# Optimization experiments

Measured on AMD Instinct MI355X. Metric: run time of the kernel, lower is better.

Reference implementation:

```python
"""Hybrid diffusion / flow-matching backbone block over latent tokens (DEPTH layers).

Inputs:  x (BATCH, SEQ, D_MODEL) noisy latent tokens on a GRID_W-wide grid,
         c (BATCH, D_MODEL) conditioning vector, ctx (BATCH, CTX_LEN, D_MODEL)
         context tokens (un-noised prefix of the same trunk), c_ctx (D_MODEL,)
         learned modulation vector for context tokens, plus per-layer weights
         stacked along a leading DEPTH axis.
Output:  (BATCH, SEQ, D_MODEL) latent stream after the final RMSNorm.

Per layer: macaron half-step SwiGLU FFN -> parallel token mixers
(short gated conv | chunked spatial-gating MLP | differential attention |
Conformer conv module) on one normalised input, each branch projected to
D_MODEL, merged by per-branch per-channel sigmoid gates, one output projection
-> macaron half-step SwiGLU FFN. Every sub-layer: RMSNorm, adaLN shift/scale,
gated residual add.
"""
import jax
import jax.numpy as jnp
from jax import lax
import numpy as np

D_MODEL = 1024
BATCH = 4
SEQ = 4096
DEPTH = 2

GRID_W = 64
CTX_LEN = 256
EPS = 1e-6
N_MOD = 9
D_FF = 2816

CONV_A_W = 256
CONV_A_K = 3
SGU_W = 256
SGU_GROUPS = 4
SGU_GROUP_W = SGU_W // SGU_GROUPS
CHUNK = 128
DA_HEADS = 4
DA_HEAD_DIM = 64
DA_W = DA_HEADS * 2 * DA_HEAD_DIM
ROPE_BASE = 10000.0
ROPE_NF = DA_HEAD_DIM // 4
Q_BLOCK = 128
CONF_W = 256
CONF_K = 31
N_BRANCH = 4

A_OFF = 0
B_OFF = A_OFF + 3 * CONV_A_W
Q_OFF = B_OFF + 2 * SGU_W
K_OFF = Q_OFF + DA_W
V_OFF = K_OFF + DA_W
D_OFF = V_OFF + DA_W
G_OFF = D_OFF + 2 * CONF_W
IN_COLS = G_OFF + N_BRANCH * D_MODEL


def rmsnorm(x, g):
    xf = x.astype(jnp.float32)
    y = xf * lax.rsqrt(jnp.mean(xf * xf, axis=-1, keepdims=True) + EPS)
    return (y * g.astype(jnp.float32)).astype(x.dtype)


def layernorm_plain(x):
    xf = x.astype(jnp.float32)
    mu = jnp.mean(xf, axis=-1, keepdims=True)
    var = jnp.mean(jnp.square(xf - mu), axis=-1, keepdims=True)
    return ((xf - mu) * lax.rsqrt(var + EPS)).astype(x.dtype)


def layernorm_affine(x, g, b):
    return (layernorm_plain(x) * g + b).astype(x.dtype)


def modulated_norm(x, g, shift, scale):
    return rmsnorm(x, g) * (1 + scale) + shift


def swiglu(h, w1, w3, w2):
    return (jax.nn.silu(h @ w1) * (h @ w3)) @ w2


def dwconv_centred(x, w):
    k = w.shape[0]
    return lax.conv_general_dilated(
        x, w[:, None, :].astype(x.dtype), window_strides=(1,),
        padding=[(k // 2, k // 2)], dimension_numbers=("NWC", "WIO", "NWC"),
        feature_group_count=x.shape[-1])


def axial_rope_tables(n_tokens):
    n_rows = n_tokens // GRID_W
    row = jnp.repeat(jnp.arange(n_rows, dtype=jnp.float32), GRID_W)
    col = jnp.tile(jnp.arange(GRID_W, dtype=jnp.float32), n_rows)
    inv = ROPE_BASE ** (-jnp.arange(ROPE_NF, dtype=jnp.float32) / ROPE_NF)
    ang = jnp.stack([row[:, None] * inv, col[:, None] * inv], axis=1)
    ang = ang[:, None, None]
    return jnp.cos(ang), jnp.sin(ang)


def apply_rope(x, cos, sin):
    xs = x.reshape(x.shape[:-1] + (2, 2, ROPE_NF))
    x1, x2 = xs[..., 0, :], xs[..., 1, :]
    cos, sin = cos.astype(x.dtype), sin.astype(x.dtype)
    out = jnp.stack([x1 * cos - x2 * sin, x2 * cos + x1 * sin], axis=-2)
    return out.reshape(x.shape)


def heads_qk(p):
    return p.reshape(p.shape[:2] + (DA_HEADS, 2, DA_HEAD_DIM))


def heads_v(p):
    return p.reshape(p.shape[:2] + (DA_HEADS, 2 * DA_HEAD_DIM))


def diff_attend(q, k, v, lam):
    s = jnp.einsum("bqhmd,bkhmd->bmhqk", q, k).astype(jnp.float32) * (DA_HEAD_DIM ** -0.5)
    p = jax.nn.softmax(s, axis=-1)
    a = p[:, 0] - lam * p[:, 1]
    return jnp.einsum("bhqk,bkhe->bqhe", a.astype(v.dtype), v)


def diff_attn_out(o, subln_g, lam_init, w_c_out):
    o = rmsnorm(o, subln_g) * (1 - lam_init)
    return o.reshape(o.shape[:2] + (DA_W,)) @ w_c_out


def short_conv_branch(p, conv_w, w_out):
    bg, cg, xin = jnp.split(p[..., A_OFF:B_OFF], 3, axis=-1)
    return (bg * dwconv_centred(cg * xin, conv_w)) @ w_out


def sgu_branch(p, w_s, b_s, w_out):
    z = jax.nn.gelu(p[..., B_OFF:Q_OFF])
    u, v = jnp.split(z, 2, axis=-1)
    v = layernorm_plain(v)
    bsz, t = v.shape[:2]
    vc = v.reshape(bsz, t // CHUNK, CHUNK, SGU_GROUPS, SGU_GROUP_W)
    s = jnp.einsum("gpq,bnqgc->bnpgc", w_s, vc) + b_s.T[:, :, None]
    return (u * s.reshape(bsz, t, SGU_W)) @ w_out


def conformer_conv_branch(p, dw, db, ln_g, ln_b, w_out):
    z = p[..., D_OFF:G_OFF]
    h = z[..., :CONF_W] * jax.nn.sigmoid(z[..., CONF_W:])
    h = dwconv_centred(h, dw) + db
    h = jax.nn.silu(layernorm_affine(h, ln_g, ln_b))
    return h @ w_out


def mix_stream(p, yc, conv_a_w, w_a_out, sgu_w, sgu_b, w_b_out,
               conf_dw, conf_db, conf_ln_g, conf_ln_b, w_d_out, w_o):
    ya = short_conv_branch(p, conv_a_w, w_a_out)
    yb = sgu_branch(p, sgu_w, sgu_b, w_b_out)
    yd = conformer_conv_branch(p, conf_dw, conf_db, conf_ln_g, conf_ln_b, w_d_out)
    g = jax.nn.sigmoid(p[..., G_OFF:]).reshape(p.shape[:2] + (N_BRANCH, D_MODEL))
    merged = g[:, :, 0] * ya + g[:, :, 1] * yb + g[:, :, 2] * yc + g[:, :, 3] * yd
    return merged @ w_o


def setup_inputs(seed: int = 0) -> dict:
    key = jax.random.key(seed)
    ks = iter(jax.random.split(key, 32))

    def nrm(shape, scale):
        return scale * jax.random.normal(next(ks), shape, jnp.float32)

    L, D = DEPTH, D_MODEL
    return {
        "x": nrm((BATCH, SEQ, D), 1.0),
        "c": nrm((BATCH, D), 1.0),
        "ctx": nrm((BATCH, CTX_LEN, D), 1.0),
        "c_ctx": nrm((D,), 1.0),
        "w_ada": nrm((L, D, N_MOD * D), 0.5 * D ** -0.5),
        "b_ada": nrm((L, N_MOD * D), 0.02),
        "norm_g": 1.0 + nrm((L, 3, D), 0.02),
        "ffn1_w1": nrm((L, D, D_FF), D ** -0.5),
        "ffn1_w3": nrm((L, D, D_FF), D ** -0.5),
        "ffn1_w2": nrm((L, D_FF, D), D_FF ** -0.5),
        "ffn2_w1": nrm((L, D, D_FF), D ** -0.5),
        "ffn2_w3": nrm((L, D, D_FF), D ** -0.5),
        "ffn2_w2": nrm((L, D_FF, D), D_FF ** -0.5),
        "w_in": nrm((L, D, IN_COLS), D ** -0.5),
        "conv_a_w": nrm((L, CONV_A_K, CONV_A_W), CONV_A_K ** -0.5),
        "w_a_out": nrm((L, CONV_A_W, D), CONV_A_W ** -0.5),
        "sgu_w": nrm((L, SGU_GROUPS, CHUNK, CHUNK), CHUNK ** -0.5),
        "sgu_b": nrm((L, SGU_GROUPS, CHUNK), 0.02),
        "w_b_out": nrm((L, SGU_W, D), SGU_W ** -0.5),
        "lam_p": nrm((L, 4, DA_HEAD_DIM), 0.1),
        "subln_g": 1.0 + nrm((L, 2 * DA_HEAD_DIM), 0.02),
        "w_c_out": nrm((L, DA_W, D), DA_W ** -0.5),
        "conf_dw": nrm((L, CONF_K, CONF_W), CONF_K ** -0.5),
        "conf_db": nrm((L, CONF_W), 0.02),
        "conf_ln_g": 1.0 + nrm((L, CONF_W), 0.02),
        "conf_ln_b": nrm((L, CONF_W), 0.02),
        "w_d_out": nrm((L, CONF_W, D), CONF_W ** -0.5),
        "w_o": nrm((L, D, D), D ** -0.5),
        "final_g": 1.0 + nrm((D,), 0.02),
    }


def reference(x, c, ctx, c_ctx, w_ada, b_ada, norm_g, ffn1_w1, ffn1_w3, ffn1_w2,
              ffn2_w1, ffn2_w3, ffn2_w2, w_in, conv_a_w, w_a_out, sgu_w, sgu_b,
              w_b_out, lam_p, subln_g, w_c_out, conf_dw, conf_db, conf_ln_g,
              conf_ln_b, w_d_out, w_o, final_g):
    bsz, n_tok = x.shape[:2]
    n_blk = n_tok // Q_BLOCK
    cos, sin = axial_rope_tables(n_tok)
    sc = jax.nn.silu(c)[:, None, :]
    scc = jax.nn.silu(c_ctx)[None, None, :]
    for l in range(DEPTH):
        last = l == DEPTH - 1
        mx = jnp.split(sc @ w_ada[l] + b_ada[l], N_MOD, axis=-1)
        mc = jnp.split(scc @ w_ada[l] + b_ada[l], N_MOD, axis=-1)
        lam_init = 0.8 - 0.6 * float(np.exp(-0.3 * l))
        lp = lam_p[l].astype(jnp.float32)
        lam = jnp.exp(jnp.sum(lp[0] * lp[1])) - jnp.exp(jnp.sum(lp[2] * lp[3])) + lam_init
        ffn1 = (ffn1_w1[l], ffn1_w3[l], ffn1_w2[l])
        ffn2 = (ffn2_w1[l], ffn2_w3[l], ffn2_w2[l])
        lw = (conv_a_w[l], w_a_out[l], sgu_w[l], sgu_b[l], w_b_out[l],
              conf_dw[l], conf_db[l], conf_ln_g[l], conf_ln_b[l], w_d_out[l], w_o[l])

        x = x + 0.5 * mx[2] * swiglu(modulated_norm(x, norm_g[l, 0], mx[0], mx[1]), *ffn1)
        ctx = ctx + 0.5 * mc[2] * swiglu(modulated_norm(ctx, norm_g[l, 0], mc[0], mc[1]), *ffn1)

        hx = modulated_norm(x, norm_g[l, 1], mx[3], mx[4])
        hc = modulated_norm(ctx, norm_g[l, 1], mc[3], mc[4])
        px = hx @ w_in[l]
        if last:
            pc_kv = hc @ w_in[l][:, K_OFF:D_OFF]
            kc, vc = heads_qk(pc_kv[..., :DA_W]), heads_v(pc_kv[..., DA_W:])
        else:
            pc = hc @ w_in[l]
            qc = heads_qk(pc[..., Q_OFF:K_OFF])
            kc = heads_qk(pc[..., K_OFF:V_OFF])
            vc = heads_v(pc[..., V_OFF:D_OFF])
        qx = apply_rope(heads_qk(px[..., Q_OFF:K_OFF]), cos, sin)
        kx = apply_rope(heads_qk(px[..., K_OFF:V_OFF]), cos, sin)
        vx = heads_v(px[..., V_OFF:D_OFF])
        k_all = jnp.concatenate([kx, kc], axis=1)
        v_all = jnp.concatenate([vx, vc], axis=1)
        qb = jnp.moveaxis(qx.reshape((bsz, n_blk, Q_BLOCK) + qx.shape[2:]), 1, 0)
        ob = lax.map(lambda qi: diff_attend(qi, k_all, v_all, lam), qb)
        ox = jnp.moveaxis(ob, 0, 1).reshape((bsz, n_tok) + ob.shape[3:])
        yc_x = diff_attn_out(ox, subln_g[l], lam_init, w_c_out[l])
        x = x + mx[5] * mix_stream(px, yc_x, *lw)

        x = x + 0.5 * mx[8] * swiglu(modulated_norm(x, norm_g[l, 2], mx[6], mx[7]), *ffn2)

        if not last:
            oc = diff_attend(qc, kc, vc, lam)
            yc_c = diff_attn_out(oc, subln_g[l], lam_init, w_c_out[l])
            ctx = ctx + mc[5] * mix_stream(pc, yc_c, *lw)
            ctx = ctx + 0.5 * mc[8] * swiglu(modulated_norm(ctx, norm_g[l, 2], mc[6], mc[7]), *ffn2)

    return rmsnorm(x, final_g)
```

## Files before the change

kernel.hip:

```cpp
#include <hip/hip_runtime.h>
#include <hip/hip_cooperative_groups.h>
#include <hip/hip_bf16.h>
#include <cstdio>
#include <cstdint>
#include <cmath>
namespace cg = cooperative_groups;
__device__ __forceinline__ int tid_now() { int t = threadIdx.x; asm volatile("" : "+v"(t)); return t; }
#ifndef MK_PER_PHASE
#define MK_PER_PHASE 0
#endif
#ifndef MK_NPH
#define MK_NPH 24
#endif
#ifndef MK_BRMASK
#define MK_BRMASK 15
#endif
#ifndef MK_REP_PH
#define MK_REP_PH -1
#endif
#ifndef MK_REP_ATTN
#define MK_REP_ATTN 1
#endif
namespace pg8 {
#define PG8_LAS __attribute__((address_space(3)))
// ... 444 lines not shown
    VRD(0); SBAR(); float sacc=(P0[0]+P0[1]); \
    GAPA(C0=__builtin_amdgcn_mfma_f32_32x32x16_bf16(kf[0],qr[0],negm,0,0,0), P0[2],P0[3],P0[4],P0[5],     pw0[0]=PKW(P0,0), pw0[1]=PKW(P0,2), pw0); \
    VRD(4); SBAR(); GAPA(C1=__builtin_amdgcn_mfma_f32_32x32x16_bf16(kf[1],qr[0],negm,0,0,0), P0[6],P0[7],P0[8],P0[9],     pw0[2]=PKW(P0,4), pw0[3]=PKW(P0,6), pw0); \
    VRD(1); SBAR(); GAPA(C0=__builtin_amdgcn_mfma_f32_32x32x16_bf16(kf[2],qr[1],C0,0,0,0),   P0[10],P0[11],P0[12],P0[13], pw1[0]=PKW(P0,8), pw1[1]=PKW(P0,10), pw1); \
    VRD(5); SBAR(); GAPA(C1=__builtin_amdgcn_mfma_f32_32x32x16_bf16(kf[3],qr[1],C1,0,0,0),   P0[14],P0[15],P1[0],P1[1],   pw1[2]=PKW(P0,12),pw1[3]=PKW(P0,14), pw1); \
    VRD(2); SBAR(); GAPA(C0=__builtin_amdgcn_mfma_f32_32x32x16_bf16(kf[4],qr[2],C0,0,0,0),   P1[2],P1[3],P1[4],P1[5],     pw2[0]=PKW(P1,0), pw2[1]=PKW(P1,2), pw2); \
    VRD(6); SBAR(); GAPA(C1=__builtin_amdgcn_mfma_f32_32x32x16_bf16(kf[5],qr[2],C1,0,0,0),   P1[6],P1[7],P1[8],P1[9],     pw2[2]=PKW(P1,4), pw2[3]=PKW(P1,6), pw2); \
    VRD(3); SBAR(); GAPA(C0=__builtin_amdgcn_mfma_f32_32x32x16_bf16(kf[6],qr[3],C0,0,0,0),   P1[10],P1[11],P1[12],P1[13], pw3[0]=PKW(P1,8), pw3[1]=PKW(P1,10), pw3); \
    VRD(7); SBAR(); GAPA(C1=__builtin_amdgcn_mfma_f32_32x32x16_bf16(kf[7],qr[3],C1,0,0,0),   P1[14],P1[15],0.f,0.f,       pw3[2]=PKW(P1,12),pw3[3]=PKW(P1,14), pw3); \
    l_reg+=sacc; \
    if(GK){DMA_K((t)+3,sl_cur);} if(GV){DMA_V((t)+1,sl_next);} \
    CMASK(C0,C1,t); \
    { float a=MX3(C0[0],C0[1],C1[0]),b=MX3(C0[2],C0[3],C1[1]); a=MX3(a,C1[2],C1[3]); \
      _Pragma("unroll") for(int r=4;r<16;r+=4){a=MX3(a,C0[r],C0[r+1]);b=MX3(b,C0[r+2],C0[r+3]);a=MX3(a,C1[r],C1[r+1]);b=MX3(b,C1[r+2],C1[r+3]);} \
      float rm=__builtin_fmaxf(a,b); { auto rr=__builtin_amdgcn_permlane32_swap(__float_as_uint(rm),__float_as_uint(rm),false,false); rm=__builtin_fmaxf(__uint_as_float(rr[0]),__uint_as_float(rr[1])); } \
      resc=false; \
      if(__builtin_expect(__any(rm>(float)THRL),0)){ const float dl=__builtin_fmaxf(rm,0.f); mhat+=dl; \
        _Pragma("unroll") for(int r=0;r<16;++r){C0[r]-=dl;C1[r]-=dl;} \
        _Pragma("unroll") for(int r=0;r<16;++r)negm[r]=-mhat; asm volatile("":"+v"(negm)); \
        const float f=__builtin_amdgcn_exp2f(-dl); l_reg*=f; if(hi==0)wsf[r32]=f; resc=true; } } \
    SBAR(); \
    GAPB(o[0]=__builtin_amdgcn_mfma_f32_32x32x16_bf16(PAF(0),VFR(0),o[0],0,0,0), C0,0); \
    GAPB(o[1]=__builtin_amdgcn_mfma_f32_32x32x16_bf16(PAF(0),VFR(4),o[1],0,0,0), C0,4); \
    KRD(GL,0); GAPB(o[0]=__builtin_amdgcn_mfma_f32_32x32x16_bf16(PAF(1),VFR(1),o[0],0,0,0), C0,8); \
    KRD(GL,1); GAPB(o[1]=__builtin_amdgcn_mfma_f32_32x32x16_bf16(PAF(1),VFR(5),o[1],0,0,0), C0,12); \
    KRD(GL,2); GAPB(o[0]=__builtin_amdgcn_mfma_f32_32x32x16_bf16(PAF(2),VFR(2),o[0],0,0,0), C1,0); \
    KRD(GL,3); GAPB(o[1]=__builtin_amdgcn_mfma_f32_32x32x16_bf16(PAF(2),VFR(6),o[1],0,0,0), C1,4); \
    GAPB(o[0]=__builtin_amdgcn_mfma_f32_32x32x16_bf16(PAF(3),VFR(3),o[0],0,0,0), C1,8); \
    GAPB(o[1]=__builtin_amdgcn_mfma_f32_32x32x16_bf16(PAF(3),VFR(7),o[1],0,0,0), C1,12); \
    }while(0)
  int t=1;
  #undef CMASK
  #define CMASK(P0,P1,t) do{}while(0)
  for(;t+5<NT;t+=2){
    STEP(pB0,pB1,pA0,pA1,t,true,true,true);     WAIT_BAR(2); RESC(); ROT();
    STEP(pA0,pA1,pB0,pB1,t+1,true,true,true);   WAIT_BAR(2); RESC(); ROT();
  }
  #undef CMASK
  #define CMASK(P0,P1,t) do{}while(0)
  #define ENDW(tt) do{ if((tt)+3<NT){WAIT_BAR(2);} else if((tt)+2<NT){WAIT_BAR(1);} else {WAIT_BAR(0);} }while(0)
  for(;t+1<NT;t+=2){
    STEP(pB0,pB1,pA0,pA1,t,(t+3<NT),(t+1<NT),(t+1<NT));       ENDW(t);   RESC(); ROT();
    STEP(pA0,pA1,pB0,pB1,t+1,(t+4<NT),(t+2<NT),(t+2<NT));     ENDW(t+1); RESC(); ROT();
  }
  STEP(pB0,pB1,pA0,pA1,NT-1,false,false,false); RESC();
  { float sacc=pB0[0]+pB0[1]; _Pragma("unroll") for(int r=2;r<16;++r)sacc+=pB0[r]; _Pragma("unroll") for(int r=0;r<16;++r)sacc+=pB1[r]; l_reg+=sacc;
    pw0=(u32x4){PKW(pB0,0),PKW(pB0,2),PKW(pB0,4),PKW(pB0,6)};pw1=(u32x4){PKW(pB0,8),PKW(pB0,10),PKW(pB0,12),PKW(pB0,14)};pw2=(u32x4){PKW(pB1,0),PKW(pB1,2),PKW(pB1,4),PKW(pB1,6)};pw3=(u32x4){PKW(pB1,8),PKW(pB1,10),PKW(pB1,12),PKW(pB1,14)};
    SBAR(); pv(o,vb0+sl_cur,PAF(0),PAF(1),PAF(2),PAF(3)); }
  #undef PKW
  #undef PAF
  #undef VFR
  #undef PIN
  #undef MX3
  #undef GAPA
  #undef GAPB
  #undef EX
  #undef VRD
  #undef KRD
  #undef STEP
  #undef ENDW
  {auto rr=__builtin_amdgcn_permlane32_swap(__float_as_uint(l_reg),__float_as_uint(l_reg),false,false);l_reg=__uint_as_float(rr[0])+__uint_as_float(rr[1]);}
  if(hi==0)wsf[32+r32]=l_reg;asm volatile("s_waitcnt lgkmcnt(0)":::"memory");
  float rli[16];
  #pragma unroll
  for(int r=0;r<16;++r)rli[r]=__builtin_amdgcn_rcpf(wsf[32+crow(r,hi)]);
  bf16*Ow=Ou+(long)(wid*QBLK)*OP;
  { bf16*stg=(bf16*)(shm+LDS_OST)+wid*2048;
    #pragma unroll
    for(int r=0;r<16;++r){const int orow=crow(r,hi);
      #pragma unroll
      for(int d0=0;d0<2;++d0)stg[orow*64+d0*32+r32]=__float2bfloat16(o[d0][r]*rli[r]);}
    asm volatile("s_waitcnt lgkmcnt(0)":::"memory");
    #pragma unroll
    for(int i=0;i<4;++i){const int row=i*8+(lane>>3),ch=lane&7; const u32x4 v=*(const u32x4*)(stg+row*64+ch*8); ATTN_STORE16(Ow+(long)row*OP+ch*8,v);} }
  asm volatile("s_waitcnt lgkmcnt(0)\n\ts_barrier":::"memory");
  #undef DMA_K
  #undef KROW
  #undef DMA_V
  #undef CMASK
  #undef START
  #undef RESC
  #undef ROT
}
constexpr int ATTN_LDS_BYTES=LDS_BYTES;
#undef SBAR
#undef WAIT_BAR
}

#define LAS __attribute__((address_space(3)))
typedef unsigned short bf16;
typedef float f32x4 __attribute__((ext_vector_type(4)));
typedef unsigned u32x4 __attribute__((ext_vector_type(4)));
typedef unsigned u32x2 __attribute__((ext_vector_type(2)));
using pg8::cvt_pk_bf16; using pg8::bf_lo; using pg8::bf_hi; using pg8::fsigmoid; using pg8::fsilu;

constexpr int NWAVES = 8, NTHR = 512;
constexpr int DM = 1024, NX = 16384, NCTX = 1024, MT = NX + NCTX, SEQ = 4096, CTXL = 256, FF = 2816, PXW = 3328, MODW = 9216, INC = 7424;
constexpr int A_OFF = 0, B_OFF = 768, Q_OFF = 1280, K_OFF = 1792, V_OFF = 2304, D_OFF = 2816, G_OFF = 3328;
constexpr float EPS = 1e-6f;
constexpr float C2 = 0.125f * 1.4426950408889634f;
constexpr int LDS_BYTES = 147456;

constexpr size_t MiB = 1u << 20;
constexpr size_t WS_MOD = 0;
constexpr size_t WS_ROPE = 512 * 1024;
constexpr size_t WS_LAM = WS_ROPE + 16384;
constexpr size_t WS_BAR = 640 * 1024;
constexpr size_t WS_W = 1 * MiB;
constexpr size_t LW_UP1 = 0, LW_DN1 = LW_UP1 + (size_t)5632 * 1024, LW_UP2 = LW_DN1 + (size_t)1024 * 2816, LW_DN2 = LW_UP2 + (size_t)5632 * 1024,
                 LW_WIN = LW_DN2 + (size_t)1024 * 2816, LW_AO = LW_WIN + (size_t)INC * 1024, LW_BO = LW_AO + 262144, LW_DO = LW_BO + 262144,
                 LW_CO = LW_DO + 262144, LW_O = LW_CO + 524288, LW_TOTAL = LW_O + 1048576;
static_assert(LW_TOTAL * 2 == 52 * MiB, "weights per layer");
constexpr size_t WS_HN = 105 * MiB;
constexpr size_t WS_PX = 139 * MiB;
constexpr size_t WS_OB = 250 * MiB;
constexpr size_t WS_GS = 284 * MiB;
constexpr size_t WS_ACTD = 316 * MiB;
constexpr size_t WS_CTX = 325 * MiB;
constexpr size_t WS_MGP = 329 * MiB;
constexpr size_t WS_END = 337 * MiB;
constexpr size_t WS_PART = WS_GS;
static_assert(WS_HN + (size_t)MT * 1024 * 2 <= WS_PX && WS_PX + (size_t)MT * PXW * 2 <= WS_OB && WS_OB + (size_t)MT * 1024 * 2 <= WS_GS && WS_ACTD + (size_t)MT * 256 * 2 <= WS_CTX, "ws map");

#define GAS __attribute__((address_space(1)))
#define XB_TMO      128
#define XB_XCNT(j)  (256  + 64 * (j))
#define XB_XSUB(j)  (1280 + 64 * (j))
#define XB_XGEN(j)  (2304 + 64 * (j))
#define XB_TOP      3328
#define XB_TOPGEN   3392
#define XCD_BAR_WORDS 3456
#define XB_SPIN_CAP (1u << 18)

__device__ __forceinline__ unsigned xb_ld(unsigned* p)              { return __hip_atomic_load(p, __ATOMIC_RELAXED, __HIP_MEMORY_SCOPE_AGENT); }
__device__ __forceinline__ unsigned xb_add(unsigned* p, unsigned v) { return __hip_atomic_fetch_add(p, v, __ATOMIC_RELAXED, __HIP_MEMORY_SCOPE_AGENT); }
__device__ __forceinline__ unsigned xb_xcc_id() { return (unsigned)__builtin_amdgcn_s_getreg((3 << 11) | 20) & 0xFu; }
#define XB_SPIN(cond, bar) do { unsigned _sp = 0; while (cond) { __builtin_amdgcn_s_sleep(1); \
    if ((++_sp & 255u) == 0u) { if (xb_ld(&(bar)[XB_TMO])) break; if (_sp > XB_SPIN_CAP) { atomicAdd(&(bar)[XB_TMO], 1u); break; } } } } while (0)

struct XcdBarrier {
    unsigned* bar; unsigned x;
    volatile LAS unsigned* st;
};

__device__ __forceinline__ XcdBarrier xcd_barrier_post(unsigned* bar, volatile LAS unsigned* st) {
    XcdBarrier b; b.bar = bar; b.x = xb_xcc_id(); b.st = st;
    if (threadIdx.x == 0) (void)xb_add(&bar[XB_XCNT(b.x)], 1u);
    return b;
}
__device__ __forceinline__ void xcd_barrier_complete(unsigned* bar, unsigned x, unsigned& nloc, unsigned& nx) {
    const unsigned G = gridDim.x * gridDim.y * gridDim.z;
    unsigned sum, cnt, mine, sp = 0u;
    for (;;) {
        sum = 0u; cnt = 0u; mine = 0u;
#pragma unroll
        for (unsigned j = 0; j < 16; ++j) { const unsigned c = xb_ld(&bar[XB_XCNT(j)]); sum += c; cnt += (c > 0u) ? 1u : 0u; mine = (j == x) ? c : mine; }
        if (sum == G) break;
        __builtin_amdgcn_s_sleep(1);
        if ((++sp & 255u) == 0u) { if (xb_ld(&bar[XB_TMO])) break; if (sp > XB_SPIN_CAP) { atomicAdd(&bar[XB_TMO], 1u); break; } }
    }
    nloc = mine > 0u ? mine : 1u; nx = cnt > 0u ? cnt : 1u;
}

__device__ __forceinline__ void xcd_barrier(const XcdBarrier& b) {
    asm volatile("s_waitcnt vmcnt(0)" ::: "memory");
    __syncthreads();
// ... 257 lines not shown
#pragma unroll
        for (int ks = 0; ks < 4; ++ks) {
            const f32x4 w0 = *(const f32x4*)(wrow + 32 * ks), w1 = *(const f32x4*)(wrow + 32 * ks + 4);
            u32x4 aw; aw.x = cvt_pk_bf16(w0.x, w0.y); aw.y = cvt_pk_bf16(w0.z, w0.w); aw.z = cvt_pk_bf16(w1.x, w1.y); aw.w = cvt_pk_bf16(w1.z, w1.w);
            const pg8::bf16x8 a = __builtin_bit_cast(pg8::bf16x8, aw);
#pragma unroll
            for (int nt = 0; nt < 4; ++nt) { const pg8::bf16x8 b = *(const LAS pg8::bf16x8*)(vt + (16 * nt + l15) * 136 + 32 * ks + 8 * quad);
                acc[nt] = __builtin_amdgcn_mfma_f32_16x16x32_bf16(a, b, acc[nt], 0, 0, 0); }
        }
#pragma unroll
        for (int i = 0; i < 4; ++i) { const int p = 16 * wave + quad * 4 + i; const float bias = pp->in[17][(l * 4 + g) * 128 + p];
            bf16* up = PX + (size_t)(ch * 128 + p) * PXW + 768 + g * 64 + l15;
#pragma unroll
            for (int nt = 0; nt < 4; ++nt) { const float uv = __uint_as_float((unsigned)up[16 * nt] << 16); up[16 * nt] = (bf16)(cvt_pk_bf16(uv * (acc[nt][i] + bias), 0.f) & 0xffffu); } }
        __syncthreads();
    }
}

__device__ __forceinline__ void branch_d(KP pp, int l, int nrows, unsigned char* lds_g, int tid, int lane, int wave, int vcu, int G) {
    const bf16* PX = (const bf16*)(pp->ws + WS_PX); bf16* AD = (bf16*)(pp->ws + WS_ACTD);
    LAS float* hs = (LAS float*)lds_g;
    LAS float* cv = (LAS float*)(lds_g + 65536);
    const float* dw = pp->in[22] + l * 31 * 256; const float* db = pp->in[23] + l * 256; const float* lg = pp->in[24] + l * 256; const float* lb = pp->in[25] + l * 256;
    const int nunits = nrows / 32;
    for (int ut = G - 1 - vcu; ut < nunits; ut += G) {
        const int R0 = ut * 32; int b0, b1; batch_bounds(R0, b0, b1);
        for (int it = tid; it < 62 * 32; it += NTHR) { const int rr = it >> 5, c0 = (it & 31) * 8; const int r = R0 - 15 + rr;
            float h[8];
            if (r >= b0 && r < b1) { float z0[8], z1[8]; unpack8(*(const u32x4*)(PX + (size_t)r * PXW + D_OFF + c0), z0); unpack8(*(const u32x4*)(PX + (size_t)r * PXW + D_OFF + 256 + c0), z1);
#pragma unroll
                for (int i = 0; i < 8; ++i) h[i] = z0[i] * fsigmoid(z1[i]); }
            else {
#pragma unroll
                for (int i = 0; i < 8; ++i) h[i] = 0.f; }
            *(LAS f32x4*)(hs + rr * 256 + c0) = (f32x4){h[0], h[1], h[2], h[3]}; *(LAS f32x4*)(hs + rr * 256 + c0 + 4) = (f32x4){h[4], h[5], h[6], h[7]}; }
        __syncthreads();
        { const int c = tid & 255, half = tid >> 8; const float bias = db[c];
            float o[16];
#pragma unroll
            for (int i = 0; i < 16; ++i) o[i] = bias;
#pragma unroll
            for (int k = 0; k < 31; ++k) { const float w = dw[k * 256 + c];
#pragma unroll
                for (int i = 0; i < 16; ++i) o[i] += w * hs[(half * 16 + i + k) * 256 + c]; }
#pragma unroll
            for (int i = 0; i < 16; ++i) cv[(half * 16 + i) * 256 + c] = o[i]; }
        __syncthreads();
#pragma unroll
        for (int i = 0; i < 4; ++i) { const int rr = wave * 4 + i; const f32x4 v = *(const LAS f32x4*)(cv + rr * 256 + 4 * lane);
            const float mean = wave_sum((v.x + v.y) + (v.z + v.w)) * (1.0f / 256.0f); const f32x4 d = v - mean;
            const float var = wave_sum((d.x * d.x + d.y * d.y) + (d.z * d.z + d.w * d.w)) * (1.0f / 256.0f); const float rstd = 1.0f / sqrtf(var + EPS);
            const f32x4 gg = *(const f32x4*)(lg + 4 * lane), bb = *(const f32x4*)(lb + 4 * lane); const f32x4 y = d * rstd * gg + bb;
            u32x2 w; w.x = cvt_pk_bf16(fsilu(y.x), fsilu(y.y)); w.y = cvt_pk_bf16(fsilu(y.z), fsilu(y.w));
            *(u32x2*)(AD + (size_t)(R0 + rr) * 256 + 4 * lane) = w; }
        __syncthreads();
    }
}

__device__ __forceinline__ void act_c(KP pp, int l, int r0, int h, int tid) {
    const bf16* OB = (const bf16*)(pp->ws + WS_OB); bf16* PX = (bf16*)(pp->ws + WS_PX); const float* LAM = (const float*)(pp->ws + WS_LAM) + l * 2;
    const float lam = LAM[0], oml = LAM[1]; const float* sg = pp->in[20] + l * 128;
    const int sub = tid & 15; f32x4 g0 = *(const f32x4*)(sg + sub * 8), g1 = *(const f32x4*)(sg + sub * 8 + 4);
#pragma unroll
    for (int it = 0; it < 8; ++it) { const int r = r0 + it * 32 + (tid >> 4);
        float a[8], b[8], o[8]; unpack8(*(const u32x4*)(OB + (size_t)r * 1024 + h * 256 + sub * 8), a); unpack8(*(const u32x4*)(OB + (size_t)r * 1024 + h * 256 + 128 + sub * 8), b);
        float s2 = 0.f;
#pragma unroll
        for (int i = 0; i < 8; ++i) { o[i] = a[i] - lam * b[i]; s2 += o[i] * o[i]; }
        s2 += __shfl_xor(s2, 1); s2 += __shfl_xor(s2, 2); s2 += __shfl_xor(s2, 4); s2 += __shfl_xor(s2, 8);
        const float rs = oml / sqrtf(s2 * (1.0f / 128.0f) + EPS);
        o[0] *= rs * g0.x; o[1] *= rs * g0.y; o[2] *= rs * g0.z; o[3] *= rs * g0.w; o[4] *= rs * g1.x; o[5] *= rs * g1.y; o[6] *= rs * g1.z; o[7] *= rs * g1.w;
        *(u32x4*)(PX + (size_t)r * PXW + Q_OFF + h * 128 + sub * 8) = pack8(o); }
}

__device__ __forceinline__ void attn_mix_phase(KP pp, int l, unsigned char* lds_g, int tid, int lane, int wave, int vcu, int G) {
    using abf = attn_body::bf16;
    const abf* PX = (const abf*)(pp->ws + WS_PX); abf* OB = (abf*)(pp->ws + WS_OB);
    const int njobs = 256 + ((l == 0) ? 16 : 0);
    for (int j = vcu; j < njobs; j += G) {
        int b, h, r0, krow0, ntm, krow1, NT;
        if (j < 256) { const int bh = j >> 4, qb = j & 15; b = bh >> 2; h = bh & 3; r0 = b * SEQ + qb * 256; krow0 = b * SEQ; ntm = 64; krow1 = NX + b * CTXL; NT = 68; }
        else { const int w = j - 256; b = w >> 2; h = w & 3; r0 = NX + b * CTXL; krow0 = r0; ntm = 4; krow1 = r0; NT = 4; }
#pragma unroll 1
        for (int me_ = 0; me_ < 4 * MK_REP_ATTN; ++me_) { const int me = me_ & 3; const int m = me >> 1, e = me & 1;
            attn_body::attn_unit<8>(PX + (size_t)r0 * PXW + Q_OFF + h * 128 + m * 64, PX + K_OFF + h * 128 + m * 64, PX + V_OFF + h * 128 + e * 64,
                                    OB + (size_t)r0 * 1024 + h * 256 + m * 128 + e * 64, krow0, ntm, krow1, NT, (char*)lds_g); }
        __threadfence(); __syncthreads(); __builtin_amdgcn_fence(__ATOMIC_ACQUIRE, "agent");
        act_c(pp, l, r0, h, tid);
        __syncthreads();
    }
    const int nrows = (l == 0) ? MT : NX;
    branch_a(pp, l, nrows, vcu * NTHR + tid, G * NTHR);
    branch_b(pp, l, nrows, lds_g, tid, vcu, G);
    branch_d(pp, l, nrows, lds_g, tid, lane, wave, vcu, G);
}

__global__ void __launch_bounds__(NTHR, 2) mega_fwd(Params p) {
    extern __shared__ __attribute__((aligned(16))) unsigned char lds[];
    cg::grid_group grid = cg::this_grid();
    KP pk = (KP)__builtin_amdgcn_kernarg_segment_ptr();
    const int ph_lo = pk->ph_lo, ph_hi = pk->ph_hi;
    volatile LAS unsigned* bst = (volatile LAS unsigned*)((LAS unsigned char*)lds + 131072 + 64);
    if (threadIdx.x < 2) bst[threadIdx.x] = 0u;
    __syncthreads();
    XcdBarrier xbar = xcd_barrier_post((unsigned*)(pk->ws + WS_BAR), bst);
    for (int pi = ph_lo; pi < ph_hi; ++pi) {
        const int ph = (MK_REP_PH >= 0 && pi > MK_REP_PH) ? pi - 1 : pi;
        KP pp = pk; asm volatile("" : "+s"(pp));
        const int tid = tid_now(), lane = tid & 63, wave = __builtin_amdgcn_readfirstlane(tid >> 6);
        const int G = gridDim.x; int bx = blockIdx.x; asm volatile("" : "+s"(bx)); const int vcu = (G % 8 == 0) ? (bx % 8) * (G / 8) + bx / 8 : bx;
        const int gw = vcu * NWAVES + wave, NGW = G * NWAVES;
        pg8::LdsPtr ldsp = (pg8::LdsPtr)lds;
        if (ph == 0) prologue(pp, lds, tid, lane, wave, vcu, G);
        else if (ph == 23) final_norm(pp, lane, gw, NGW);
        else {
            const int l = (ph - 1) / 11, s = (ph - 1) % 11;
            bf16* HN = (bf16*)(pp->ws + WS_HN); bf16* PX = (bf16*)(pp->ws + WS_PX); bf16* MG = (bf16*)(pp->ws + WS_OB);
            const bf16* WB = (const bf16*)(pp->ws + WS_W) + (size_t)l * LW_TOTAL;
            if (s == 0 || s == 3 || s == 8) norm_phase(pp, l, s == 0 ? 0 : (s == 3 ? 1 : 2), lane, gw, NGW);
            else if (s == 1 || s == 9) {
                const int Mrows = (l == 1 && s == 9) ? NX : MT;
                pg8::Gemm g{HN, WB + (s == 1 ? LW_UP1 : LW_UP2), 1024, 1024, 1024}; pg8::StaticOrder S; S.init(Mrows, 5632, G, bx);
                pg8::EpiSwiGLU E{PX};
                pg8::gemm_phase<pg8::EpiSwiGLU, pg8::StaticOrder, true, true>(ldsp, g, S, E);
            } else if (s == 2 || s == 7 || s == 10) {
                const bool first = (l == 0 && s == 2); const bool ctxrows = !(l == 1 && s != 2);
                float* CTX = (float*)(pp->ws + WS_CTX); const float* MOD = (const float*)(pp->ws + WS_MOD) + (size_t)l * 5 * MODW;
                const bf16* A = (s == 7) ? MG : PX; const int lda = (s == 7) ? 1024 : FF; const int K = lda;
                const bf16* W = WB + (s == 2 ? LW_DN1 : (s == 7 ? LW_O : LW_DN2));
                { pg8::Gemm g{A, W, lda, K, K}; pg8::StaticOrder S; S.init(NX, 1024, G, bx);
                  pg8::EpiRes E{first ? pp->in[0] : pp->out, CTX, pp->out, CTX, MOD + (s == 2 ? 2 : (s == 7 ? 5 : 8)) * 1024, (s == 7) ? 1.0f : 0.5f};
                  pg8::gemm_phase<pg8::EpiRes, pg8::StaticOrder, true, true>(ldsp, g, S, E); }
                if (ctxrows && (bx & 1) == 1) {
                    KP pq = pk; asm volatile("" : "+s"(pq));
                    const int j = bx >> 1, ut = j >> 3, sp = j & 7;
                    pg8::OneUnit S1{pg8::Unit{64 + (ut >> 2), ut & 3}};
                    const bf16* WB2 = (const bf16*)(pq->ws + WS_W) + (size_t)l * LW_TOTAL; float* PT = (float*)(pq->ws + WS_PART) + (size_t)sp * 1048576;
                    const bf16* A2; const bf16* W2; int ld2, kc;
                    if (s == 7) { const int kh = (sp & 1) * 512;
                        A2 = (const bf16*)(pq->ws + WS_MGP) + (size_t)(sp >> 1) * 1048576 - (size_t)NX * 1024 + kh; W2 = WB2 + LW_O + kh; ld2 = 1024; kc = 512;
                    } else { const int k0 = (sp < 6) ? sp * 384 : 2304 + (sp - 6) * 256;
                        A2 = (const bf16*)(pq->ws + WS_PX) + k0; W2 = WB2 + (s == 2 ? LW_DN1 : LW_DN2) + k0; ld2 = FF; kc = (sp < 6) ? 384 : 256; }
                    pg8::Gemm g{A2, W2, ld2, ld2, kc}; pg8::EpiPart E{PT};
                    pg8::gemm_phase<pg8::EpiPart, pg8::OneUnit, true, true>(ldsp, g, S1, E);
                }
            } else if (s == 4) {
                pg8::Gemm g{HN, WB + LW_WIN, 1024, 1024, 1024}; pg8::StaticOrder S; S.init(MT, PXW, G, bx);
                pg8::EpiWin E{PX, (const float*)(pp->ws + WS_ROPE), (const float*)(pp->ws + WS_ROPE) + 1024, C2};
                pg8::gemm_phase<pg8::EpiWin, pg8::StaticOrder, true, true>(ldsp, g, S, E);
            } else if (s == 5) attn_mix_phase(pp, l, lds, tid, lane, wave, vcu, G);
            else if (s == 6) {
                const int nctx = (l == 0 && (bx & 3) == 1) ? 1 : 0;
                pg8::StaticOrder S; S.init(NX, 1024, G, bx); pg8::Unit u;
                for (int i = 0; i < 1 + nctx; ++i) {
                    int br_lo = 0, br_hi = 4;
                    if (i == 0) { if (!S.next(0, u)) continue; }
                    else { const int j = bx >> 2, ut = j >> 2; u.pm = 64 + (ut >> 2); u.pn = ut & 3; br_lo = j & 3; br_hi = br_lo + 1; }
#pragma unroll 1
                    for (int br = br_lo; br < br_hi; ++br) {
                        if (!((MK_BRMASK >> br) & 1)) continue;
                        KP pq = pk; asm volatile("" : "+s"(pq));
                        bf16* GSw = (bf16*)(pq->ws + WS_GS) + (size_t)bx * 65536; const bf16* HN2 = (const bf16*)(pq->ws + WS_HN);
                        const bf16* WB2 = (const bf16*)(pq->ws + WS_W) + (size_t)l * LW_TOTAL;
                        pg8::OneUnit S1{u};
                        { pg8::Gemm g{HN2, WB2 + LW_WIN + (size_t)(G_OFF + br * 1024) * 1024, 1024, 1024, 1024}; pg8::EpiGate E{GSw};
                          pg8::gemm_phase<pg8::EpiGate, pg8::OneUnit, true, true>(ldsp, g, S1, E); }
                        const bf16* PX2 = (const bf16*)(pq->ws + WS_PX);
                        const bf16* A = (br == 0) ? PX2 + A_OFF : (br == 1) ? PX2 + B_OFF : (br == 2) ? PX2 + Q_OFF : (const bf16*)(pq->ws + WS_ACTD);
                        const int lda = (br == 3) ? 256 : PXW; const int K = (br == 2) ? 512 : 256;
// ... 46 lines not shown
```

Measured before the change: 3.169 ms.

## Fuse both V halves into one attention pass to reuse QK^T scores

Adds an attention unit that processes the full 128-wide V head dimension in one pass, keeping four output accumulators, instead of running the attention twice per Q/K half (once per 64-wide V half). This halves the QK^T MFMA work, the softmax exponentials and the K loads per job. In exchange it uses more accumulator registers and more LDS for V staging, so occupancy or register spills are a risk.

```diff
diff --git a/kernel.hip b/kernel.hip
--- a/kernel.hip
+++ b/kernel.hip
@@ -550,6 +550,85 @@
   #undef RESC
   #undef ROT
 }
+
+template<int THRL> __device__ __forceinline__ void attn_unit2(const bf16*Qu,const bf16*__restrict__ Kc,const bf16*__restrict__ Vc,bf16*Ou,int krow0,int nt_main,int krow1,int NT,char*shm){
+  const int tid=tid_now(),lane=tid&63,r32=lane&31,hi=lane>>5; const int wid=__builtin_amdgcn_readfirstlane(tid>>6);
+  constexpr int KS=8192,VS=16384,L_K=0,L_V=3*KS,L_WS=L_V+3*VS,L_OST=L_WS+NW*64*4;
+  const bf16*Qw=Qu+(long)(wid*QBLK)*QP;
+  const unsigned lds0=(unsigned)(uintptr_t)shm;
+  float*wsf=(float*)(shm+L_WS)+wid*64;
+  const bf16*ksrc=Kc+(long)lane*QP+wid*8;
+  const bf16*vsrc=Vc+(long)(16*(wid&3)+(lane>>2))*QP+(wid>>2)*32+(lane&3)*8;
+  const unsigned kdst=lds0+L_K+wid*1024, vdst=lds0+L_V+wid*1024;
+  #define KROW2(t) (((t)<nt_main)?(krow0+(t)*KVBLK):(krow1+((t)-nt_main)*KVBLK))
+  #define DMA2(t,s) do{ const long ro_=(long)KROW2(t)*QP; glds16(ksrc+ro_,(unsigned)__builtin_amdgcn_readfirstlane(kdst+(s)*KS)); \
+      glds16(vsrc+ro_,(unsigned)__builtin_amdgcn_readfirstlane(vdst+(s)*VS)); glds16(vsrc+ro_+64,(unsigned)__builtin_amdgcn_readfirstlane(vdst+(s)*VS+8192)); }while(0)
+  const int vb0=(int)(lds0+L_V)+((lane>>4)&1)*32+(lane&3)*8+(4*hi+((lane&15)>>2))*64;
+  DMA2(0,0); if(NT>1) DMA2(1,1);
+  bf16x8 qr[4];
+  #pragma unroll
+  for(int d0=0;d0<4;++d0)qr[d0]=*reinterpret_cast<const bf16x8*>(&Qw[(long)r32*QP+d0*16+hi*8]);
+  float mhat=0.f,l_reg=0.f; f32x16 o[4]; o[0]=f32x16{};o[1]=f32x16{};o[2]=f32x16{};o[3]=f32x16{}; f32x16 negm=f32x16{};
+  int sl=0;
+  for(int t=0;t<NT;++t){
+    if(t+1<NT) asm volatile("s_waitcnt vmcnt(3) lgkmcnt(0)\n\ts_barrier":::"memory"); else asm volatile("s_waitcnt vmcnt(0) lgkmcnt(0)\n\ts_barrier":::"memory");
+    if(t+2<NT){ const int s2=(sl==0)?2:sl-1; DMA2(t+2,s2); }
+    f32x16 p0,p1; qkt(p0,p1,shm+L_K+sl*KS,qr,negm,r32,hi);
+    float rm=p0[0];
+    #pragma unroll
+    for(int r=0;r<16;++r){ rm=__builtin_fmaxf(rm,p0[r]); rm=__builtin_fmaxf(rm,p1[r]); }
+    { auto rr=__builtin_amdgcn_permlane32_swap(__float_as_uint(rm),__float_as_uint(rm),false,false); rm=__builtin_fmaxf(__uint_as_float(rr[0]),__uint_as_float(rr[1])); }
+    bool resc=false;
+    if(t==0){ mhat=rm;
+      #pragma unroll
+      for(int r=0;r<16;++r){p0[r]-=rm;p1[r]-=rm;}
+      #pragma unroll
+      for(int r=0;r<16;++r)negm[r]=-mhat; }
+    else if(__any(rm>(float)THRL)){ const float dl=__builtin_fmaxf(rm,0.f); mhat+=dl;
+      #pragma unroll
+      for(int r=0;r<16;++r){p0[r]-=dl;p1[r]-=dl;}
+      #pragma unroll
+      for(int r=0;r<16;++r)negm[r]=-mhat;
+      const float f=__builtin_amdgcn_exp2f(-dl); l_reg*=f; if(hi==0)wsf[r32]=f; resc=true; }
+    float sacc=0.f;
+    #pragma unroll
+    for(int r=0;r<16;++r){ p0[r]=__builtin_amdgcn_exp2f(p0[r]); p1[r]=__builtin_amdgcn_exp2f(p1[r]); sacc+=p0[r]+p1[r]; }
+    l_reg+=sacc;
+    u32x4 pw0,pw1,pw2,pw3;
+    pw0=(u32x4){cvtpk_s(p0[0],p0[1]),cvtpk_s(p0[2],p0[3]),cvtpk_s(p0[4],p0[5]),cvtpk_s(p0[6],p0[7])};
+    pw1=(u32x4){cvtpk_s(p0[8],p0[9]),cvtpk_s(p0[10],p0[11]),cvtpk_s(p0[12],p0[13]),cvtpk_s(p0[14],p0[15])};
+    pw2=(u32x4){cvtpk_s(p1[0],p1[1]),cvtpk_s(p1[2],p1[3]),cvtpk_s(p1[4],p1[5]),cvtpk_s(p1[6],p1[7])};
+    pw3=(u32x4){cvtpk_s(p1[8],p1[9]),cvtpk_s(p1[10],p1[11]),cvtpk_s(p1[12],p1[13]),cvtpk_s(p1[14],p1[15])};
+    if(resc){ asm volatile("s_waitcnt lgkmcnt(0)":::"memory");
+      #pragma unroll
+      for(int r=0;r<16;++r){ const float f=wsf[crow(r,hi)];
+        #pragma unroll
+        for(int d_=0;d_<4;++d_) o[d_][r]*=f; } }
+    pv(o,  vb0+sl*VS,     __builtin_bit_cast(bf16x8,pw0),__builtin_bit_cast(bf16x8,pw1),__builtin_bit_cast(bf16x8,pw2),__builtin_bit_cast(bf16x8,pw3));
+    pv(o+2,vb0+sl*VS+8192,__builtin_bit_cast(bf16x8,pw0),__builtin_bit_cast(bf16x8,pw1),__builtin_bit_cast(bf16x8,pw2),__builtin_bit_cast(bf16x8,pw3));
+    sl=(sl==2)?0:sl+1;
+  }
+  {auto rr=__builtin_amdgcn_permlane32_swap(__float_as_uint(l_reg),__float_as_uint(l_reg),false,false);l_reg=__uint_as_float(rr[0])+__uint_as_float(rr[1]);}
+  if(hi==0)wsf[32+r32]=l_reg; asm volatile("s_waitcnt lgkmcnt(0)":::"memory");
+  float rli[16];
+  #pragma unroll
+  for(int r=0;r<16;++r)rli[r]=__builtin_amdgcn_rcpf(wsf[32+crow(r,hi)]);
+  bf16*Ow=Ou+(long)(wid*QBLK)*OP; bf16*stg=(bf16*)(shm+L_OST)+wid*2048;
+  #pragma unroll
+  for(int e=0;e<2;++e){
+    #pragma unroll
+    for(int r=0;r<16;++r){const int orow=crow(r,hi);
+      #pragma unroll
+      for(int d0=0;d0<2;++d0)stg[orow*64+d0*32+r32]=__float2bfloat16(o[2*e+d0][r]*rli[r]);}
+    asm volatile("s_waitcnt lgkmcnt(0)":::"memory");
+    #pragma unroll
+    for(int i=0;i<4;++i){const int row=i*8+(lane>>3),ch=lane&7; const u32x4 v=*(const u32x4*)(stg+row*64+ch*8); ATTN_STORE16(Ow+(long)row*OP+e*64+ch*8,v);}
+    asm volatile("s_waitcnt lgkmcnt(0)":::"memory");
+  }
+  asm volatile("s_waitcnt lgkmcnt(0)\n\ts_barrier":::"memory");
+  #undef KROW2
+  #undef DMA2
+}
 constexpr int ATTN_LDS_BYTES=LDS_BYTES;
 #undef SBAR
 #undef WAIT_BAR
@@ -973,9 +1052,9 @@
         if (j < 256) { const int bh = j >> 4, qb = j & 15; b = bh >> 2; h = bh & 3; r0 = b * SEQ + qb * 256; krow0 = b * SEQ; ntm = 64; krow1 = NX + b * CTXL; NT = 68; }
         else { const int w = j - 256; b = w >> 2; h = w & 3; r0 = NX + b * CTXL; krow0 = r0; ntm = 4; krow1 = r0; NT = 4; }
 #pragma unroll 1
-        for (int me_ = 0; me_ < 4 * MK_REP_ATTN; ++me_) { const int me = me_ & 3; const int m = me >> 1, e = me & 1;
-            attn_body::attn_unit<8>(PX + (size_t)r0 * PXW + Q_OFF + h * 128 + m * 64, PX + K_OFF + h * 128 + m * 64, PX + V_OFF + h * 128 + e * 64,
-                                    OB + (size_t)r0 * 1024 + h * 256 + m * 128 + e * 64, krow0, ntm, krow1, NT, (char*)lds_g); }
+        for (int me_ = 0; me_ < 2 * MK_REP_ATTN; ++me_) { const int m = me_ & 1;
+            attn_body::attn_unit2<8>(PX + (size_t)r0 * PXW + Q_OFF + h * 128 + m * 64, PX + K_OFF + h * 128 + m * 64, PX + V_OFF + h * 128,
+                                     OB + (size_t)r0 * 1024 + h * 256 + m * 128, krow0, ntm, krow1, NT, (char*)lds_g); }
         __threadfence(); __syncthreads(); __builtin_amdgcn_fence(__ATOMIC_ACQUIRE, "agent");
         act_c(pp, l, r0, h, tid);
         __syncthreads();
```

New measurement: 3.110 ms. About the same (-1.9%).
